# Optimization experiments

Measured on AMD Instinct MI355X. Metric: run time of the kernel, lower is better.

The kernel has to match this reference:

```python
"""Hybrid bidirectional encoder trunk (DEPTH=2 interleaved layers), applied to two request groups with the same weights.

Layer i: h = RMSNorm(x); z = h @ w_in[i] (one combined input projection) whose columns are partitioned into
  [token-mixer group (3*MIX_WIDTH) | memory cross-attention queries (XATTN_WIDTH) | SiLU gate (BRANCH_WIDTH)].
  token mixer (i mod 2):
    0: gated short convolution  B * conv3_centred(C * u)   (depthwise, width 3, bidirectional)
    1: 2-D neighbourhood attention over the (ROWS, GRID_W) token grid, min(8, ROWS) x 16 clamped window,
       learned per-head bias over the 2-D offset
  memory branch: 4-head cross-attention into RMSNorm(mem) (256 memory tokens)
  y = concat(mixer_out, memory_out) * silu(gate); x = x + y @ w_out[i].
Final RMSNorm.
Inputs:  x_prompt (BATCH, SEQ, D_MODEL), x_sample (DEC_BATCH, DEC_SEQ, D_MODEL),
         mem_prompt (BATCH, N_MEM, D_MODEL), mem_sample (DEC_BATCH, N_MEM, D_MODEL), weights.
Outputs: (y_prompt (BATCH, SEQ, D_MODEL), y_sample (DEC_BATCH, DEC_SEQ, D_MODEL)).
"""
import jax, jax.numpy as jnp
from jax import lax
import numpy as np

D_MODEL = 1024
BATCH = 4
SEQ = 8192
DEPTH = 2
DEC_BATCH = 1
DEC_SEQ = 16384

GRID_W = 64
N_MEM = 256
MIX_WIDTH = 3 * D_MODEL // 2
XATTN_WIDTH = D_MODEL // 2
BRANCH_WIDTH = MIX_WIDTH + XATTN_WIDTH
IN_WIDTH = 3 * MIX_WIDTH + XATTN_WIDTH + BRANCH_WIDTH
NA_HEAD_DIM = 64
NA_HEADS = MIX_WIDTH // NA_HEAD_DIM
XATTN_HEADS = 4
XATTN_HEAD_DIM = XATTN_WIDTH // XATTN_HEADS
CONV_WIDTH = 3
NA_WIN_H = 8
NA_WIN_W = 16
NA_QBLOCK_W = 16
NA_KBLOCK_W = NA_QBLOCK_W + NA_WIN_W
N_CONV_LAYERS = (DEPTH + 1) // 2
N_NA_LAYERS = DEPTH // 2
RMS_EPS = 1e-6
NEG_INF = -1e30


def rms_norm(x, w):
    x32 = x.astype(jnp.float32)
    y = x32 * lax.rsqrt(jnp.mean(x32 * x32, axis=-1, keepdims=True) + RMS_EPS)
    return (y * w.astype(jnp.float32)).astype(x.dtype)


def short_conv_mixer(b_gate, c_gate, u, conv_w, conv_b):
    seq = u.shape[1]
    half = CONV_WIDTH // 2
    v = jnp.pad(c_gate * u, ((0, 0), (half, half), (0, 0)))
    conv = sum(v[:, j:j + seq] * conv_w[j] for j in range(CONV_WIDTH)) + conv_b
    return b_gate * conv


def _na_column_tables():
    n_cb = GRID_W // NA_QBLOCK_W
    qcol = np.arange(GRID_W).reshape(n_cb, NA_QBLOCK_W)
    kstart = np.clip(np.arange(n_cb) * NA_QBLOCK_W - NA_WIN_W // 2, 0, GRID_W - NA_KBLOCK_W)
    kcol = kstart[:, None] + np.arange(NA_KBLOCK_W)[None, :]
    cstart = np.clip(qcol - NA_WIN_W // 2, 0, GRID_W - NA_WIN_W)
    rel = kcol[:, None, :] - cstart[:, :, None]
    valid = (rel >= 0) & (rel < NA_WIN_W)
    dx = np.clip(kcol[:, None, :] - qcol[:, :, None] + NA_WIN_W - 1, 0, 2 * NA_WIN_W - 2)
    return kcol.astype(np.int32), valid, dx.astype(np.int32)


def neighborhood_attention(q, k, v, rpb):
    bsz, seq = q.shape[0], q.shape[1]
    rows = seq // GRID_W
    win_h = min(NA_WIN_H, rows)
    n_cb = GRID_W // NA_QBLOCK_W
    kcol_np, valid_np, dx_np = _na_column_tables()
    kcol = jnp.asarray(kcol_np)
    mask = jnp.asarray(valid_np)[:, :, None, :]
    dx = jnp.asarray(dx_np)
    scale = NA_HEAD_DIM ** -0.5
    kg = k.reshape(bsz, rows, GRID_W, NA_HEADS, NA_HEAD_DIM)
    vg = v.reshape(bsz, rows, GRID_W, NA_HEADS, NA_HEAD_DIM)
    q_rows = jnp.moveaxis(q.reshape(bsz, rows, GRID_W, NA_HEADS, NA_HEAD_DIM), 1, 0)
    q_rows = q_rows.reshape(rows, bsz, n_cb, NA_QBLOCK_W, NA_HEADS, NA_HEAD_DIM)

    def one_row(args):
        r, q_r = args
        r0 = jnp.clip(r - win_h // 2, 0, rows - win_h)
        k_r = lax.dynamic_slice_in_dim(kg, r0, win_h, axis=1)
        v_r = lax.dynamic_slice_in_dim(vg, r0, win_h, axis=1)
        k_b = k_r[:, :, kcol]
        v_b = v_r[:, :, kcol]
        s = jnp.einsum('bnihd,banjhd->bhniaj', q_r, k_b).astype(jnp.float32) * scale
        dy = r0 + jnp.arange(win_h) - r + NA_WIN_H - 1
        bias = rpb[:, dy[:, None, None, None], dx[None]]
        s = s + jnp.transpose(bias, (0, 2, 3, 1, 4)).astype(jnp.float32)
        s = jnp.where(mask, s, NEG_INF)
        p = jax.nn.softmax(s.reshape(s.shape[:4] + (-1,)), axis=-1).reshape(s.shape)
        o = jnp.einsum('bhniaj,banjhd->bnihd', p.astype(v_b.dtype), v_b)
        return o.reshape(bsz, GRID_W, NA_HEADS, NA_HEAD_DIM)

    out = lax.map(one_row, (jnp.arange(rows), q_rows))
    return jnp.moveaxis(out, 0, 1).reshape(bsz, seq, NA_HEADS * NA_HEAD_DIM)


def memory_attention(q, mem_k, mem_v):
    bsz, seq = q.shape[0], q.shape[1]
    s = jnp.einsum('bshd,bmhd->bhsm', q, mem_k).astype(jnp.float32) * (XATTN_HEAD_DIM ** -0.5)
    p = jax.nn.softmax(s, axis=-1)
    o = jnp.einsum('bhsm,bmhd->bshd', p.astype(mem_v.dtype), mem_v)
    return o.reshape(bsz, seq, XATTN_WIDTH)


def _trunk(x, mem, norm_w, w_in, w_out, mem_norm_w, w_mem_kv, conv_w, conv_b, na_rpb, final_norm_w):
    bsz, seq, _ = x.shape
    splits = [MIX_WIDTH, 2 * MIX_WIDTH, 3 * MIX_WIDTH, 3 * MIX_WIDTH + XATTN_WIDTH]
    for i in range(DEPTH):
        h = rms_norm(x, norm_w[i])
        z = h @ w_in[i]
        p0, p1, p2, q_mem, gate = jnp.split(z, splits, axis=-1)
        if i % 2 == 0:
            mix = short_conv_mixer(p0, p1, p2, conv_w[i // 2], conv_b[i // 2])
        else:
            hs = (bsz, seq, NA_HEADS, NA_HEAD_DIM)
            mix = neighborhood_attention(p0.reshape(hs), p1.reshape(hs), p2.reshape(hs), na_rpb[i // 2])
        mkv = rms_norm(mem, mem_norm_w[i]) @ w_mem_kv[i]
        mk, mv = jnp.split(mkv, 2, axis=-1)
        ms = (mem.shape[0], mem.shape[1], XATTN_HEADS, XATTN_HEAD_DIM)
        xo = memory_attention(q_mem.reshape(bsz, seq, XATTN_HEADS, XATTN_HEAD_DIM), mk.reshape(ms), mv.reshape(ms))
        y = jnp.concatenate([mix, xo], axis=-1) * jax.nn.silu(gate)
        x = x + y @ w_out[i]
    return rms_norm(x, final_norm_w)


def setup_inputs(seed: int = 0) -> dict:
    key = jax.random.key(seed)
    ks = jax.random.split(key, 13)
    f32 = jnp.float32

    def nrm(k, shape, s):
        return jax.random.normal(k, shape, f32) * s

    return {
        'x_prompt': nrm(ks[0], (BATCH, SEQ, D_MODEL), 1.0),
        'x_sample': nrm(ks[1], (DEC_BATCH, DEC_SEQ, D_MODEL), 1.0),
        'mem_prompt': nrm(ks[2], (BATCH, N_MEM, D_MODEL), 1.0),
        'mem_sample': nrm(ks[3], (DEC_BATCH, N_MEM, D_MODEL), 1.0),
        'norm_w': 1.0 + nrm(ks[4], (DEPTH, D_MODEL), 0.02),
        'w_in': nrm(ks[5], (DEPTH, D_MODEL, IN_WIDTH), D_MODEL ** -0.5),
        'w_out': nrm(ks[6], (DEPTH, BRANCH_WIDTH, D_MODEL), BRANCH_WIDTH ** -0.5),
        'mem_norm_w': 1.0 + nrm(ks[7], (DEPTH, D_MODEL), 0.02),
        'w_mem_kv': nrm(ks[8], (DEPTH, D_MODEL, 2 * XATTN_WIDTH), D_MODEL ** -0.5),
        'conv_w': nrm(ks[9], (N_CONV_LAYERS, CONV_WIDTH, MIX_WIDTH), CONV_WIDTH ** -0.5),
        'conv_b': nrm(ks[10], (N_CONV_LAYERS, MIX_WIDTH), 0.02),
        'na_rpb': nrm(ks[11], (N_NA_LAYERS, NA_HEADS, 2 * NA_WIN_H - 1, 2 * NA_WIN_W - 1), 0.1),
        'final_norm_w': 1.0 + nrm(ks[12], (D_MODEL,), 0.02),
    }


def reference(x_prompt, x_sample, mem_prompt, mem_sample, norm_w, w_in, w_out, mem_norm_w, w_mem_kv,
              conv_w, conv_b, na_rpb, final_norm_w):
    y_prompt = _trunk(x_prompt, mem_prompt, norm_w, w_in, w_out, mem_norm_w, w_mem_kv,
                      conv_w, conv_b, na_rpb, final_norm_w)
    y_sample = _trunk(x_sample, mem_sample, norm_w, w_in, w_out, mem_norm_w, w_mem_kv,
                      conv_w, conv_b, na_rpb, final_norm_w)
    return (y_prompt, y_sample)
```

## Files before the change

### kernel.hip

```cpp
#include <hip/hip_runtime.h>
#include <cstdio>
#include <cstdint>
namespace pg8 {
#define PG8_LAS __attribute__((address_space(3)))
typedef unsigned short bf16_t;
typedef short bf16x8 __attribute__((ext_vector_type(8)));
typedef float f32x4 __attribute__((ext_vector_type(4)));
typedef unsigned u32x4 __attribute__((ext_vector_type(4)));
constexpr int BM = 256, BK = 64, HALF = 128, HTB = HALF * BK * 2  , STAGE_BYTES = 8 * HTB, NXCD = 8, WGM = 8;

__host__ __device__ __forceinline__ int lds_byte(int r, int c) { const int st = (r >> 4) * 2 + (c >> 5), rr = r & 15, cc = c & 31, ob = rr * 64 + cc * 2; return st * 1024 + (ob ^ (((ob >> 9) & 1) << 5)); }
__host__ __device__ __forceinline__ void stage_rc(int b, int& R, int& C) { const int st = b / 1024, sb = b % 1024, swz = sb ^ (((sb >> 9) & 1) << 5); R = (st >> 1) * 16 + swz / 64; C = (st & 1) * 32 + (swz % 64) / 2; }
__host__ __device__ __forceinline__ int perm32(int rho) { const int n = rho >> 4, i = rho & 15; return 8 * (i >> 2) + 4 * n + (i & 3); }

struct Unit { int pm, pn; };
struct Gemm { const bf16_t* A; const bf16_t* Bt; int M, N, K; };

struct StaticOrder {
    int nM, nN, nwg, G, c;
    __host__ __device__ void init(int M, int N, int G_, int c_) { nM = M / BM; nN = N / BM; nwg = nM * nN; G = G_; c = c_; }
    __host__ __device__ bool next(int i, Unit& u) const {
        const long L = (long)i * G + c; if (L >= nwg) return false;
        int wgid = (int)L; { const int q = nwg / NXCD, r = nwg % NXCD, xcd = wgid % NXCD, off = wgid / NXCD; wgid = (xcd < r ? xcd * (q + 1) : r * (q + 1) + (xcd - r) * q) + off; }
        const int nig = WGM * nN, gid = wgid / nig, fm = gid * WGM, gsz = (nM - fm) < WGM ? (nM - fm) : WGM;
// ... 417 lines not shown
}
__device__ __forceinline__ void rms_row_to_bf16(const float* xrow, const float* w, bf16* orow, int lane) {
    const GAS f32x4* xr = (const GAS f32x4*)xrow + lane; const GAS f32x4* wr = (const GAS f32x4*)w + lane;
    f32x4 v[4]; float s = 0.f;
#pragma unroll
    for (int j = 0; j < 4; ++j) { v[j] = xr[64 * j]; s += (v[j].x * v[j].x + v[j].y * v[j].y) + (v[j].z * v[j].z + v[j].w * v[j].w); }
    const float rstd = 1.f / sqrtf(wave_sum(s) * (1.f / DM) + RMS_EPS);
    GAS unsigned long long* o8 = (GAS unsigned long long*)orow + lane;
#pragma unroll
    for (int j = 0; j < 4; ++j) { const f32x4 ww = wr[64 * j];
        o8[64 * j] = (unsigned long long)pk2(v[j].x * rstd * ww.x, v[j].y * rstd * ww.y) | ((unsigned long long)pk2(v[j].z * rstd * ww.z, v[j].w * rstd * ww.w) << 32); }
}
__device__ __forceinline__ void rms_row_to_f32(const float* xrow, const float* w, float* orow, int lane) {
    const GAS f32x4* xr = (const GAS f32x4*)xrow + lane; const GAS f32x4* wr = (const GAS f32x4*)w + lane;
    f32x4 v[4]; float s = 0.f;
#pragma unroll
    for (int j = 0; j < 4; ++j) { v[j] = xr[64 * j]; s += (v[j].x * v[j].x + v[j].y * v[j].y) + (v[j].z * v[j].z + v[j].w * v[j].w); }
    const float rstd = 1.f / sqrtf(wave_sum(s) * (1.f / DM) + RMS_EPS);
    GAS f32x4* o = (GAS f32x4*)orow + lane;
#pragma unroll
    for (int j = 0; j < 4; ++j) { const f32x4 ww = wr[64 * j]; o[64 * j] = (v[j] * rstd) * ww; }
}

struct Ptrs {
    const float *xp, *xs, *memp, *mems, *norm_w, *w_in, *w_out, *mem_norm_w, *w_mem_kv, *conv_w, *conv_b, *na_rpb, *final_norm_w;
    float* out;
    bf16 *W1T, *W2T, *WKVT, *MEMN, *MKV, *HB, *Y, *Z;
    unsigned char *KIMG, *VTIMG;
    bf16 *YF, *ZX; float* EDGE;
};

__device__ __forceinline__ void phase_prep(const Ptrs& P, LAS unsigned char* lds, int gw, int NGW, int wave, int lane) {
    LAS float* scr = (LAS float*)(lds + RING_OFF + wave * 16384);
    constexpr int I_W1 = (DM / 64) * (INW / 32), I_W2 = (BRW / 64) * (DM / 32), I_KV = (DM / 64) * (DM / 32);
    constexpr int NITEMS = 2 * (I_W1 + I_W2 + I_KV);
    for (int it = gw; it < NITEMS; it += NGW) {
        int r = it;
        if (r < I_W1) { transpose_item<true>(P.w_in, DM, INW, P.W1T, scr, r, lane); continue; } r -= I_W1;
        if (r < I_W1) { transpose_item<false>(P.w_in + (size_t)DM * INW, DM, INW, P.W1T + (size_t)INW * DM, scr, r, lane); continue; } r -= I_W1;
        if (r < 2 * I_W2) { const int l = r / I_W2; transpose_item<false>(P.w_out + (size_t)l * BRW * DM, BRW, DM, P.W2T + (size_t)l * DM * BRW, scr, r % I_W2, lane); continue; } r -= 2 * I_W2;
        { const int l = r / I_KV; transpose_item<false>(P.w_mem_kv + (size_t)l * DM * DM, DM, DM, P.WKVT + (size_t)l * DM * DM, scr, r % I_KV, lane); }
    }
    for (int m = gw; m < 2 * MEMROWS; m += NGW) { const int l = m / MEMROWS, r = m % MEMROWS;
        const float* src = (r < 1024) ? P.memp + (size_t)r * DM : P.mems + (size_t)(r - 1024) * DM;
        rms_row_to_bf16(src, P.mem_norm_w + l * DM, P.MEMN + (size_t)m * DM, lane); }
    for (int m = gw; m < TOK; m += NGW) { const float* src = (m < 32768) ? P.xp + (size_t)m * DM : P.xs + (size_t)(m - 32768) * DM;
        rms_row_to_bf16(src, P.norm_w, P.HB + (size_t)m * DM, lane); }
}

__device__ __forceinline__ void phase_conv(const Ptrs& P, int chunk, int gt, int NGT) {
    const int seqlen = (chunk == 2) ? 16384 : 8192;
    const bf16* z = P.Z; bf16* y = P.Y;
    for (int it = gt; it < CH * (MIXW / 8); it += NGT) {
        const int tl = it / (MIXW / 8), cg = it % (MIXW / 8), ch = cg * 8;
        const int ts = tl % seqlen; const bool hp = ts > 0, hn = ts < seqlen - 1;
        const bf16* zr = z + (size_t)tl * INW + ch;
        const v4u p0 = *(const GAS v4u*)(zr + ZQ), p1 = *(const GAS v4u*)(zr + ZK), p2 = *(const GAS v4u*)(zr + ZV), gg = *(const GAS v4u*)(zr + ZG);
        v4u a1 = (v4u){0, 0, 0, 0}, a2 = a1, b1 = a1, b2 = a1;
        if (hp) { a1 = *(const GAS v4u*)(zr - INW + ZK); a2 = *(const GAS v4u*)(zr - INW + ZV); }
        if (hn) { b1 = *(const GAS v4u*)(zr + INW + ZK); b2 = *(const GAS v4u*)(zr + INW + ZV); }
        float cw0[8], cw1[8], cw2[8], cb[8];
#pragma unroll
        for (int j = 0; j < 8; ++j) { cw0[j] = P.conv_w[ch + j]; cw1[j] = P.conv_w[MIXW + ch + j]; cw2[j] = P.conv_w[2 * MIXW + ch + j]; cb[j] = P.conv_b[ch + j]; }
        v4u o;
#pragma unroll
        for (int w = 0; w < 4; ++w) {
            float r[2];
#pragma unroll
            for (int e = 0; e < 2; ++e) {
                const int j = 2 * w + e;
                const float vp = e ? bfhi(a1[w]) * bfhi(a2[w]) : bflo(a1[w]) * bflo(a2[w]);
                const float vc = e ? bfhi(p1[w]) * bfhi(p2[w]) : bflo(p1[w]) * bflo(p2[w]);
                const float vn = e ? bfhi(b1[w]) * bfhi(b2[w]) : bflo(b1[w]) * bflo(b2[w]);
                const float conv = vp * cw0[j] + vc * cw1[j] + vn * cw2[j] + cb[j];
                const float b = e ? bfhi(p0[w]) : bflo(p0[w]);
                const float g = e ? bfhi(gg[w]) : bflo(gg[w]);
                r[e] = b * conv * silu(g);
            }
            o[w] = pk2(r[0], r[1]);
        }
        *(GAS v4u*)(y + (size_t)tl * BRW + ch) = o;
    }
}

__device__ __forceinline__ void phase_na_naive(const Ptrs& P, int chunk, int gw, int NGW, int lane) {
    const int seqlen = (chunk == 2) ? 16384 : 8192; const int rows = seqlen / 64;
    const bf16* z = P.Z; bf16* y = P.Y; const float* rpb = P.na_rpb;
    for (int task = gw; task < CH * NAH; task += NGW) {
        const int tl = task / NAH, h = task % NAH;
        const int ss = (tl / seqlen) * seqlen, ts = tl - ss, r = ts >> 6, c = ts & 63;
        int r0 = r - 4; r0 = r0 < 0 ? 0 : (r0 > rows - 8 ? rows - 8 : r0);
        int c0 = c - 8; c0 = c0 < 0 ? 0 : (c0 > 48 ? 48 : c0);
        v4u qv[8];
        { const GAS v4u* qp = (const GAS v4u*)(z + (size_t)tl * INW + ZQ + h * 64);
#pragma unroll
          for (int i = 0; i < 8; ++i) qv[i] = qp[i]; }
        float lg[2];
#pragma unroll
        for (int u = 0; u < 2; ++u) {
            const int kk = lane + 64 * u, a = kk >> 4, j = kk & 15;
            const int kt = ss + (r0 + a) * 64 + c0 + j;
            const GAS v4u* kp = (const GAS v4u*)(z + (size_t)kt * INW + ZK + h * 64);
            float dot = 0.f;
#pragma unroll
            for (int i = 0; i < 8; ++i) { const v4u kv = kp[i];
#pragma unroll
                for (int w = 0; w < 4; ++w) dot += bflo(qv[i][w]) * bflo(kv[w]) + bfhi(qv[i][w]) * bfhi(kv[w]); }
            lg[u] = dot * 0.125f + rpb[(h * 15 + (r0 + a - r + 7)) * 31 + (c0 + j - c + 15)];
        }
        const float mx = wave_max(fmaxf(lg[0], lg[1]));
        float pe[2]; pe[0] = __expf(lg[0] - mx); pe[1] = __expf(lg[1] - mx);
        const float inv = 1.f / wave_sum(pe[0] + pe[1]);
        pe[0] *= inv; pe[1] *= inv;
        float o = 0.f;
#pragma unroll
        for (int u = 0; u < 2; ++u)
            for (int kl = 0; kl < 64; ++kl) {
                const float p = __shfl(pe[u], kl);
                const int kk = kl + 64 * u, a = kk >> 4, j = kk & 15;
                const int kt = ss + (r0 + a) * 64 + c0 + j;
                o += p * bf2f(z[(size_t)kt * INW + ZV + h * 64 + lane]);
            }
        const float g = bf2f(z[(size_t)tl * INW + ZG + h * 64 + lane]);
        y[(size_t)tl * BRW + h * 64 + lane] = (bf16)f2bf(o * silu(g));
    }
}

__device__ __forceinline__ void phase_xattn_naive(const Ptrs& P, int layer, int chunk, int gw, int NGW, int lane) {
    const bf16* z = P.Z; bf16* y = P.Y;
    for (int task = gw; task < CH * XH; task += NGW) {
        const int tl = task / XH, h = task % XH;
        const int g = chunk * CH + tl, s = (g < 32768) ? (g >> 13) : 4;
        const bf16* kb = P.MKV + ((size_t)layer * MEMROWS + s * 256) * DM + h * 128;
        const bf16* vb = kb + 512;
        v4u qv[16];
        { const GAS v4u* qp = (const GAS v4u*)(z + (size_t)tl * INW + ZQM + h * 128);
#pragma unroll
          for (int i = 0; i < 16; ++i) qv[i] = qp[i]; }
        float lg[4];
#pragma unroll
        for (int u = 0; u < 4; ++u) {
            const int key = lane + 64 * u;
            const GAS v4u* kp = (const GAS v4u*)(kb + (size_t)key * DM);
            float dot = 0.f;
#pragma unroll
            for (int i = 0; i < 16; ++i) { const v4u kv = kp[i];
#pragma unroll
                for (int w = 0; w < 4; ++w) dot += bflo(qv[i][w]) * bflo(kv[w]) + bfhi(qv[i][w]) * bfhi(kv[w]); }
            lg[u] = dot * 0.08838834764831845f;
        }
        const float mx = wave_max(fmaxf(fmaxf(lg[0], lg[1]), fmaxf(lg[2], lg[3])));
        float pe[4]; float sm = 0.f;
#pragma unroll
        for (int u = 0; u < 4; ++u) { pe[u] = __expf(lg[u] - mx); sm += pe[u]; }
        const float inv = 1.f / wave_sum(sm);
        float o0 = 0.f, o1 = 0.f;
#pragma unroll
        for (int u = 0; u < 4; ++u)
            for (int kl = 0; kl < 64; ++kl) {
                const float p = __shfl(pe[u], kl) * inv;
                const unsigned vv = *(const GAS unsigned*)(vb + (size_t)(kl + 64 * u) * DM + 2 * lane);
                o0 += p * bflo(vv); o1 += p * bfhi(vv);
            }
        const unsigned gg = *(const GAS unsigned*)(z + (size_t)tl * INW + ZG + MIXW + h * 128 + 2 * lane);
        *(GAS unsigned*)(y + (size_t)tl * BRW + MIXW + h * 128 + 2 * lane) = pk2(o0 * silu(bflo(gg)), o1 * silu(bfhi(gg)));
    }
}

__device__ __forceinline__ void phase_edgefix(const Ptrs& P, int gt, int NGT) {
    for (int it = gt; it < 192 * 2 * (MIXW / 4); it += NGT) {
        const int c4 = it % (MIXW / 4), tw = it / (MIXW / 4), which = tw & 1, pm = tw >> 1, ch = c4 * 4;
        const int t = pm * 256 + (which ? 255 : 0), tn = which ? t + 1 : t - 1;
        const bool has = which ? (tn < TOK && !((tn % 8192 == 0) && tn <= 32768)) : !((t % 8192 == 0) && t <= 32768);
        const float* eb = P.EDGE + (size_t)pm * pg8::EDGE_TILE_FLOATS + (which ? 3 * MIXW : 0) + ch;
        const f32x4 pg = *(const GAS f32x4*)(eb), yp = *(const GAS f32x4*)(eb + 2 * MIXW);
        f32x4 y = yp;
        if (has) { const int pn_ = which ? pm + 1 : pm - 1;
            const f32x4 vn = *(const GAS f32x4*)(P.EDGE + (size_t)pn_ * pg8::EDGE_TILE_FLOATS + (which ? 0 : 3 * MIXW) + MIXW + ch);
            const f32x4 w = *(const GAS f32x4*)(P.conv_w + (which ? 2 * MIXW : 0) + ch);
            y = yp + pg * w * vn; }
        typedef unsigned u32x2 __attribute__((ext_vector_type(2)));
        u32x2 o; o.x = pk2(y[0], y[1]); o.y = pk2(y[2], y[3]);
        *(GAS u32x2*)(P.YF + (size_t)t * BRW + ch) = o;
    }
}
namespace xa {
typedef short bf16x8 __attribute__((ext_vector_type(8)));
typedef float f32x16 __attribute__((ext_vector_type(16)));
typedef float f32x2_t __attribute__((ext_vector_type(2))); typedef __bf16 bf16x2_t __attribute__((ext_vector_type(2)));
typedef unsigned u32x4 __attribute__((ext_vector_type(4)));
__device__ __forceinline__ int crow(int r, int h) { return (r & 3) + 8 * (r >> 2) + 4 * h; }
__device__ __forceinline__ unsigned cvtpk(float lo, float hi) { f32x2_t v = {lo, hi}; bf16x2_t b = __builtin_convertvector(v, bf16x2_t); return __builtin_bit_cast(unsigned, b); }
__device__ __forceinline__ int pos2key16(int p) { return 8 * ((p & 7) >> 2) + 4 * (p >> 3) + (p & 3); }
constexpr int XSCR_OFF = RING_BYTES + 1024;
constexpr float C2 = 0.08838834764831845f * 1.4426950408889634f;

__device__ __forceinline__ void xattn_unit(LAS unsigned char* lds, const bf16* qsrc, int qld, const bf16* gsrc, int gld, bf16* yd, int yld, int row0, const unsigned char* kimg, const unsigned char* vtimg, int tid) {
    const int lane = tid & 63, wid = __builtin_amdgcn_readfirstlane(tid >> 6), r32 = lane & 31, hh = lane >> 5;
    { const unsigned char* src = (wid < 4 ? kimg : vtimg - 65536) + (size_t)wid * 16384 + lane * 16;
#pragma unroll
      for (int i = 0; i < 16; ++i) __builtin_amdgcn_global_load_lds((const GAS unsigned*)(src + i * 1024), (LAS unsigned*)(lds + wid * 16384 + i * 1024), 16, 0, 0); }
    bf16x8 qf[8];
    { const bf16* qp = qsrc + (size_t)(row0 + wid * 32 + r32) * qld + hh * 8;
#pragma unroll
      for (int ks = 0; ks < 8; ++ks) qf[ks] = *(const GAS bf16x8*)(qp + ks * 16); }
    asm volatile("s_waitcnt vmcnt(0)" ::: "memory");
    __syncthreads();
    f32x16 s[8];
#pragma unroll
    for (int kb = 0; kb < 8; ++kb) {
        const int key = kb * 32 + r32;
        f32x16 acc;
#pragma unroll
        for (int i = 0; i < 16; ++i) acc[i] = 0.f;
#pragma unroll
        for (int ks = 0; ks < 8; ++ks) {
            const bf16x8 a = *(const LAS bf16x8*)(lds + key * 256 + (((2 * ks + hh) ^ (key & 15)) << 4));
            acc = __builtin_amdgcn_mfma_f32_32x32x16_bf16(a, qf[ks], acc, 0, 0, 0);
        }
        s[kb] = acc;
    }
    float m = s[0][0];
#pragma unroll
    for (int kb = 0; kb < 8; ++kb)
#pragma unroll
        for (int r = 0; r < 16; ++r) m = fmaxf(m, s[kb][r]);
    m = fmaxf(m, __shfl_xor(m, 32));
    const float mc = m * C2;
    float lsum = 0.f;
#pragma unroll
    for (int kb = 0; kb < 8; ++kb)
#pragma unroll
        for (int r = 0; r < 16; ++r) { const float p = __builtin_amdgcn_exp2f(s[kb][r] * C2 - mc); s[kb][r] = p; lsum += p; }
    lsum += __shfl_xor(lsum, 32);
    __syncthreads();
    f32x16 o[4];
#pragma unroll
    for (int db = 0; db < 4; ++db)
#pragma unroll
        for (int i = 0; i < 16; ++i) o[db][i] = 0.f;
#pragma unroll
    for (int kb = 0; kb < 8; ++kb)
#pragma unroll
        for (int st = 0; st < 2; ++st) {
            u32x4 pw;
#pragma unroll
            for (int j = 0; j < 4; ++j) pw[j] = cvtpk(s[kb][8 * st + 2 * j], s[kb][8 * st + 2 * j + 1]);
            const bf16x8 pa = __builtin_bit_cast(bf16x8, pw);
            const int c = 4 * kb + 2 * st + hh;
#pragma unroll
            for (int db = 0; db < 4; ++db) {
                const int d = db * 32 + r32;
                const bf16x8 b = *(const LAS bf16x8*)(lds + 65536 + d * 512 + ((((c & 15) ^ (d & 15)) | (c & 16)) << 4));
                o[db] = __builtin_amdgcn_mfma_f32_32x32x16_bf16(pa, b, o[db], 0, 0, 0);
            }
        }
    LAS float* lsc = (LAS float*)(lds + XSCR_OFF + wid * 128);
    if (hh == 0) lsc[r32] = lsum;
    asm volatile("s_waitcnt lgkmcnt(0)" ::: "memory");
    LAS bf16* stg = (LAS bf16*)(lds + wid * 8192);
#pragma unroll
    for (int r = 0; r < 16; ++r) {
        const int q = crow(r, hh); const float rl = 1.0f / lsc[q];
#pragma unroll
        for (int db = 0; db < 4; ++db) stg[q * 128 + db * 32 + r32] = (bf16)f2bf(o[db][r] * rl);
    }
    asm volatile("s_waitcnt lgkmcnt(0)" ::: "memory");
#pragma unroll
    for (int i = 0; i < 8; ++i) {
        const int idx = i * 64 + lane, row = idx >> 4, ch = idx & 15;
        const u32x4 ov = *(const LAS u32x4*)(stg + row * 128 + ch * 8);
        const size_t grow = (size_t)(row0 + wid * 32 + row);
        const u32x4 gv = *(const GAS u32x4*)(gsrc + grow * gld + ch * 8);
        u32x4 w;
#pragma unroll
        for (int j = 0; j < 4; ++j) w[j] = pk2(bflo(ov[j]) * silu(bflo(gv[j])), bfhi(ov[j]) * silu(bfhi(gv[j])));
        *(GAS u32x4*)(yd + grow * yld + ch * 8) = w;
    }
    __syncthreads();
}
}

__device__ __forceinline__ void phase_img(const bf16* MKV, unsigned char* KIMG, unsigned char* VTIMG, int gt, int NGT) {
    for (int it = gt; it < 40 * 4096; it += NGT) {
        const int img = it >> 12, key = (it >> 4) & 255, c = it & 15, ls = img >> 2, h = img & 3;
        const v4u v = *(const GAS v4u*)(MKV + ((size_t)ls * 256 + key) * DM + h * 128 + c * 8);
        *(GAS v4u*)(KIMG + (size_t)img * 65536 + key * 256 + ((c ^ (key & 15)) << 4)) = v;
    }
    for (int it = gt; it < 40 * 4096; it += NGT) {
        const int img = it >> 12, d = (it >> 5) & 127, c = it & 31, ls = img >> 2, h = img & 3;
        const bf16* vsrc = MKV + (size_t)ls * 256 * DM + 512 + h * 128 + d;
        unsigned short e[8];
#pragma unroll
        for (int j = 0; j < 8; ++j) { const int p = c * 8 + j, key = (p & ~15) + xa::pos2key16(p & 15); e[j] = vsrc[(size_t)key * DM]; }
        v4u v; v.x = e[0] | ((unsigned)e[1] << 16); v.y = e[2] | ((unsigned)e[3] << 16); v.z = e[4] | ((unsigned)e[5] << 16); v.w = e[6] | ((unsigned)e[7] << 16);
        *(GAS v4u*)(VTIMG + (size_t)img * 65536 + d * 512 + ((((c & 15) ^ (d & 15)) | (c & 16)) << 4)) = v;
    }
}
namespace na {
typedef short bf16x8 __attribute__((ext_vector_type(8)));
typedef short s16x4 __attribute__((ext_vector_type(4)));
typedef float f32x4 __attribute__((ext_vector_type(4)));
typedef unsigned u32x4 __attribute__((ext_vector_type(4)));
constexpr int V_OFF = 61440, RPB_OFF = RING_BYTES + 2048, STG_OFF = RING_BYTES + 4096;
constexpr float LOG2E = 1.4426950408889634f, QS = 0.125f * LOG2E;
__device__ __forceinline__ int clampi(int v, int lo, int hi) { return v < lo ? lo : (v > hi ? hi : v); }
__device__ __forceinline__ s16x4 vtr(unsigned addr) { return __builtin_bit_cast(s16x4, __builtin_amdgcn_ds_read_tr16_b64_v4i16((LAS s16x4*)addr)); }
struct UnitDesc { int seqstart, rows, band, cb, h; };
#define NA_BAR() do { asm volatile("s_waitcnt lgkmcnt(0)" ::: "memory"); __builtin_amdgcn_s_barrier(); asm volatile("" ::: "memory"); } while (0)

__device__ __forceinline__ void stage_image(LAS unsigned char* lds, const bf16* z, const UnitDesc& d, int which, int wid, int lane) {
    const int lo = clampi(d.band * 8 - 4, 0, d.rows - 15), kstart = clampi(16 * d.cb - 8, 0, 32);
    const int key8 = lane >> 3, cp = lane & 7;
    const bf16* zb = z + (size_t)(d.seqstart + lo * 64 + kstart) * INW + (which ? ZV : ZK) + d.h * 64;
#pragma unroll
    for (int j = 0; j < 8; ++j) {
        const int pp = wid + 8 * j;
        if (pp < 60) {
            const int a15 = pp >> 2, key = (pp & 3) * 8 + key8, sw = key >> 1;
            const int c = which ? ((((cp >> 1) ^ (sw & 3)) << 1) | (cp & 1)) : (cp ^ (sw & 7));
            __builtin_amdgcn_global_load_lds((const GAS unsigned*)(zb + (size_t)(a15 * 64 + key) * INW + c * 8), (LAS unsigned*)(lds + which * V_OFF + pp * 1024), 16, 0, 0);
        }
    }
}

template <class Sched> __device__ __forceinline__ void na_phase(LAS unsigned char* lds, const bf16* z, bf16* y, const float* rpb, const Sched& S, int tid) {
    const int lane = tid & 63, wid = __builtin_amdgcn_readfirstlane(tid >> 6), l16 = lane & 15, g = lane >> 4;
    UnitDesc cur, nxt;
    if (!S.next(0, cur)) return;
    stage_image(lds, z, cur, 0, wid, lane); stage_image(lds, z, cur, 1, wid, lane);
    for (int ui = 0;; ++ui) {
        const bool has_next = S.next(ui + 1, nxt);
        const int r = cur.band * 8 + wid, h = cur.h, cb = cur.cb, rows = cur.rows;
        const int lo = clampi(cur.band * 8 - 4, 0, rows - 15), r0 = clampi(r - 4, 0, rows - 8), kstart = clampi(16 * cb - 8, 0, 32);
        if (tid < 465) ((LAS float*)(lds + RPB_OFF))[tid] = rpb[h * 465 + tid] * LOG2E;
        const size_t qtok = (size_t)(cur.seqstart + r * 64 + cb * 16 + l16);
        const bf16x8 qf0 = *(const GAS bf16x8*)(z + qtok * INW + ZQ + h * 64 + g * 8), qf1 = *(const GAS bf16x8*)(z + qtok * INW + ZQ + h * 64 + 32 + g * 8);
        u32x4 gv[2];
#pragma unroll
        for (int i2 = 0; i2 < 2; ++i2) { const int idx = i2 * 64 + lane, q = idx >> 3, ch = idx & 7;
            gv[i2] = *(const GAS u32x4*)(z + (size_t)(cur.seqstart + r * 64 + cb * 16 + q) * INW + ZG + h * 64 + ch * 8); }
        const int qcol = cb * 16 + l16, cs = clampi(qcol - 8, 0, 48), dyb = r0 - r + 7;
        int dxo[8]; bool vld[8];
#pragma unroll
        for (int e = 0; e < 8; ++e) { const int kcol = kstart + 16 * (e >> 2) + 4 * g + (e & 3); vld[e] = (kcol >= cs) && (kcol < cs + 16); dxo[e] = clampi(kcol - qcol + 15, 0, 30); }
        asm volatile("s_waitcnt vmcnt(0)" ::: "memory");
        NA_BAR();
        const int slot0 = r0 - lo;
        f32x4 s[8][2];
#pragma unroll
        for (int a = 0; a < 8; ++a)
#pragma unroll
            for (int cbk = 0; cbk < 2; ++cbk) {
                const int key = 16 * cbk + l16, sw = (key >> 1) & 7;
                LAS unsigned char* kb = lds + (slot0 + a) * 4096 + key * 128;
                const bf16x8 a0 = *(const LAS bf16x8*)(kb + ((g ^ sw) << 4)), a1 = *(const LAS bf16x8*)(kb + (((4 + g) ^ sw) << 4));
                f32x4 acc = (f32x4){0.f, 0.f, 0.f, 0.f};
                acc = __builtin_amdgcn_mfma_f32_16x16x32_bf16(a0, qf0, acc, 0, 0, 0);
                acc = __builtin_amdgcn_mfma_f32_16x16x32_bf16(a1, qf1, acc, 0, 0, 0);
                s[a][cbk] = acc;
            }
        NA_BAR();
        if (has_next) stage_image(lds, z, nxt, 0, wid, lane);
        const LAS float* rp = (const LAS float*)(lds + RPB_OFF);
        float m = -INFINITY;
#pragma unroll
        for (int a = 0; a < 8; ++a)
#pragma unroll
            for (int e = 0; e < 8; ++e) {
                float t = s[a][e >> 2][e & 3] * QS + rp[(a + dyb) * 31 + dxo[e]];
                t = vld[e] ? t : -INFINITY;
                s[a][e >> 2][e & 3] = t; m = fmaxf(m, t);
            }
        m = fmaxf(m, __shfl_xor(m, 16)); m = fmaxf(m, __shfl_xor(m, 32));
        float lsum = 0.f;
#pragma unroll
        for (int a = 0; a < 8; ++a)
#pragma unroll
            for (int e = 0; e < 8; ++e) { const float p = __builtin_amdgcn_exp2f(s[a][e >> 2][e & 3] - m); s[a][e >> 2][e & 3] = p; lsum += p; }
        lsum += __shfl_xor(lsum, 16); lsum += __shfl_xor(lsum, 32);
        f32x4 o[4];
#pragma unroll
        for (int db = 0; db < 4; ++db) o[db] = (f32x4){0.f, 0.f, 0.f, 0.f};
        const int qq = l16 >> 2, pq = l16 & 3, klo = 4 * g + qq;
        const unsigned vlane = (unsigned)(uintptr_t)(lds + V_OFF) + klo * 128 + 8 * pq;
        const int vsw = (klo >> 1) & 3;
#pragma unroll
        for (int a = 0; a < 8; ++a) {
            u32x4 pw; pw[0] = xa::cvtpk(s[a][0][0], s[a][0][1]); pw[1] = xa::cvtpk(s[a][0][2], s[a][0][3]); pw[2] = xa::cvtpk(s[a][1][0], s[a][1][1]); pw[3] = xa::cvtpk(s[a][1][2], s[a][1][3]);
            const bf16x8 pa = __builtin_bit_cast(bf16x8, pw);
            const unsigned vb = vlane + (slot0 + a) * 4096;
#pragma unroll
            for (int db = 0; db < 4; ++db) {
                const s16x4 vl = vtr(vb + ((db ^ vsw) << 5)), vh = vtr(vb + 2048 + ((db ^ vsw) << 5));
                const bf16x8 b = (bf16x8){vl[0], vl[1], vl[2], vl[3], vh[0], vh[1], vh[2], vh[3]};
                o[db] = __builtin_amdgcn_mfma_f32_16x16x32_bf16(pa, b, o[db], 0, 0, 0);
            }
        }
        NA_BAR();
        if (has_next) stage_image(lds, z, nxt, 1, wid, lane);
        float rl[4];
#pragma unroll
        for (int i = 0; i < 4; ++i) rl[i] = 1.0f / __shfl(lsum, 4 * g + i);
        LAS bf16* stg = (LAS bf16*)(lds + STG_OFF + wid * 2048);
#pragma unroll
        for (int db = 0; db < 4; ++db)
#pragma unroll
            for (int i = 0; i < 4; ++i) stg[(4 * g + i) * 64 + 16 * db + l16] = (bf16)f2bf(o[db][i] * rl[i]);
        asm volatile("s_waitcnt lgkmcnt(0)" ::: "memory");
#pragma unroll
        for (int i2 = 0; i2 < 2; ++i2) {
            const int idx = i2 * 64 + lane, q = idx >> 3, ch = idx & 7;
            const u32x4 ov = *(const LAS u32x4*)(stg + q * 64 + ch * 8);
            const size_t tok = (size_t)(cur.seqstart + r * 64 + cb * 16 + q);
            u32x4 w;
#pragma unroll
            for (int j = 0; j < 4; ++j) w[j] = pk2(bflo(ov[j]) * silu(bflo(gv[i2][j])), bfhi(ov[j]) * silu(bfhi(gv[i2][j])));
            *(GAS u32x4*)(y + tok * BRW + h * 64 + ch * 8) = w;
        }
        if (!has_next) break;
        cur = nxt;
    }
    __syncthreads();
}
#undef NA_BAR
struct XcdOrder {
    int G, vcu, seqlen;
    __device__ __forceinline__ bool next(int i, UnitDesc& d) const {
        const int rows = seqlen / 64, bps = rows / 8;
        int b32, h, cb;
        if (G % 8 == 0 && G >= 8) { const int per = G / 8, x = vcu / per, j = vcu % per, e = i * per + j; if (e >= 384) return false; b32 = e / 12; const int rem = e % 12; h = 3 * x + (rem >> 2); cb = rem & 3; }
        else { const int u = i * G + vcu; if (u >= 3072) return false; cb = u & 3; h = (u >> 2) % NAH; b32 = (u >> 2) / NAH; }
        d.seqstart = (b32 / bps) * seqlen; d.rows = rows; d.band = b32 % bps; d.cb = cb; d.h = h; return true;
    }
};
}
struct Args { const float* in[13]; float* out; unsigned char* ws; int ph_lo, ph_hi; };
__global__ void __launch_bounds__(NWAVES * 64, 2) fwd_kernel(Args args) {
    extern __shared__ __attribute__((aligned(16))) unsigned char lds_raw[];
    LAS unsigned char* lds = (LAS unsigned char*)lds_raw;
    volatile LAS unsigned* MISC = (volatile LAS unsigned*)(lds + MISC_OFF);
#define KARG(off) karg64<(off)>()
#define LOAD_PTRS() Ptrs P; do { unsigned char* ws_ = (unsigned char*)(GAS unsigned char*)KARG(112); \
    P.xp = (const float*)(const GAS float*)KARG(0); P.xs = (const float*)(const GAS float*)KARG(8); P.memp = (const float*)(const GAS float*)KARG(16); P.mems = (const float*)(const GAS float*)KARG(24); P.norm_w = (const float*)(const GAS float*)KARG(32); \
    P.w_in = (const float*)(const GAS float*)KARG(40); P.w_out = (const float*)(const GAS float*)KARG(48); P.mem_norm_w = (const float*)(const GAS float*)KARG(56); P.w_mem_kv = (const float*)(const GAS float*)KARG(64); P.conv_w = (const float*)(const GAS float*)KARG(72); \
    P.conv_b = (const float*)(const GAS float*)KARG(80); P.na_rpb = (const float*)(const GAS float*)KARG(88); P.final_norm_w = (const float*)(const GAS float*)KARG(96); P.out = (float*)(GAS float*)KARG(104); \
    P.W1T = (bf16*)(ws_ + WS_W1T); P.W2T = (bf16*)(ws_ + WS_W2T); P.WKVT = (bf16*)(ws_ + WS_WKVT); P.MEMN = (bf16*)(ws_ + WS_MEMN); P.MKV = (bf16*)(ws_ + WS_MKV); \
    P.HB = (bf16*)(ws_ + WS_HB); P.Y = (bf16*)(ws_ + WS_Y); P.Z = (bf16*)(ws_ + WS_Z); P.KIMG = ws_ + WS_KIMG; P.VTIMG = ws_ + WS_VTIMG; P.YF = (bf16*)(ws_ + WS_YF); P.ZX = (bf16*)(ws_ + WS_ZX); P.EDGE = (float*)(ws_ + WS_EDGE); } while (0)
    for (int u = threadIdx.x; u < (LDS_BYTES - LDSCTL_OFF) / 4; u += NWAVES * 64) ((LAS unsigned*)(lds + LDSCTL_OFF))[u] = 0u;
    __syncthreads();
    const int lo = args.ph_lo, hi = args.ph_hi;
    if (hi - lo > 1) (void)xcd_barrier_post((unsigned*)((gu32*)((GAS unsigned char*)KARG(112) + WS_CTL) + CW_BAR), MISC + 8);

    for (int ph = lo; ph < hi; ++ph) {
        int tid = threadIdx.x; asm volatile("" : "+v"(tid));
        int bx = blockIdx.x; asm volatile("" : "+s"(bx));
        int G = gridDim.x; asm volatile("" : "+s"(G));
        const int lane = tid & 63, wave = __builtin_amdgcn_readfirstlane(tid >> 6);
        const int vcu = (G % 8 == 0) ? (bx % 8) * (G / 8) + bx / 8 : bx;
        const int gw = vcu * NWAVES + wave, NGW = G * NWAVES;
        const int gt = vcu * (NWAVES * 64) + tid, NGT = G * NWAVES * 64;
        LOAD_PTRS();
        if (ph == PH_PREP) {
            phase_prep(P, lds, gw, NGW, wave, lane);
        } else if (ph == PH_MKV) {
            for (int l = 0; l < 2; ++l) {
                pg8::Gemm g{P.MEMN + (size_t)l * MEMROWS * DM, P.WKVT + (size_t)l * DM * DM, MEMROWS, DM, DM};
                pg8::StaticOrder S; S.init(MEMROWS, DM, G, (bx + 128 * l) % G);
                pg8::EpiBf16<0> E{P.MKV + (size_t)l * MEMROWS * DM, DM, nullptr, 0, 0, 1.f};
                pg8::gemm_phase<pg8::EpiBf16<0>, pg8::StaticOrder, true, true>(lds + RING_OFF, g, S, E, tid);
            }
        } else if (ph == PH_IMG) {
            phase_img(P.MKV, P.KIMG, P.VTIMG, gt, NGT);
        } else if (ph == PH_G1_0) {
            pg8::Gemm g{P.HB, P.W1T, TOK, INW, DM};
            pg8::StaticOrder S; S.init(TOK, INW, G, bx);
            pg8::EpiConv E{P.YF, P.ZX, P.EDGE, P.conv_w, P.conv_b, lds + XL_OFF};
            pg8::gemm_phase<pg8::EpiConv, pg8::StaticOrder, true, true>(lds + RING_OFF, g, S, E, tid);
        } else if (ph == PH_MIX_0) {
            phase_edgefix(P, gt, NGT);
            for (int u = vcu; u < (TOK / 256) * XH; u += G) {
                const int pm = u >> 2, h = u & 3, grow = pm * 256, seq = (grow < 32768) ? (grow >> 13) : 4, img = seq * 4 + h;
                xa::xattn_unit(lds, P.ZX + h * 128, 1024, P.ZX + 512 + h * 128, 1024, P.YF + MIXW + h * 128, BRW, grow, P.KIMG + (size_t)img * 65536, P.VTIMG + (size_t)img * 65536, tid);
            }
        } else if (ph == PH_G2_0) {
            pg8::Gemm g{P.YF, P.W2T, TOK, DM, BRW};
            pg8::StaticOrder S; S.init(TOK, DM, G, bx);
            pg8::EpiRes2 E{P.xp, P.xs, P.out, 128};
            pg8::gemm_phase<pg8::EpiRes2, pg8::StaticOrder, true, true>(lds + RING_OFF, g, S, E, tid);
        } else if (ph == PH_NORM_0) {
            for (int m = gw; m < TOK; m += NGW) rms_row_to_bf16(P.out + (size_t)m * DM, P.norm_w + DM, P.HB + (size_t)m * DM, lane);
        } else if (ph == PH_NORM_1) {
            for (int m = gw; m < TOK; m += NGW) rms_row_to_f32(P.out + (size_t)m * DM, P.final_norm_w, P.out + (size_t)m * DM, lane);
        } else {
            const int r = ph - PH_L1, chunk = r / 3, kind = r % 3;
            if (kind == 0) {
                pg8::Gemm g{P.HB + (size_t)chunk * CH * DM, P.W1T + (size_t)INW * DM, CH, INW, DM};
                pg8::StaticOrder S; S.init(CH, INW, G, bx);
                pg8::EpiBf16<0> E{P.Z, INW, nullptr, 0, 0, 1.f};
                pg8::gemm_phase<pg8::EpiBf16<0>, pg8::StaticOrder, true, true>(lds + RING_OFF, g, S, E, tid);
            } else if (kind == 1) {
                { na::XcdOrder S{G, vcu, (chunk == 2) ? 16384 : 8192}; na::na_phase(lds, P.Z, P.Y, P.na_rpb, S, tid); }
                for (int u = vcu; u < (CH / 256) * XH; u += G) {
                    const int pm = u >> 2, h = u & 3, grow = chunk * CH + pm * 256, seq = (grow < 32768) ? (grow >> 13) : 4, img = (5 + seq) * 4 + h;
                    xa::xattn_unit(lds, P.Z + ZQM + h * 128, INW, P.Z + ZG + MIXW + h * 128, INW, P.Y + MIXW + h * 128, BRW, pm * 256, P.KIMG + (size_t)img * 65536, P.VTIMG + (size_t)img * 65536, tid);
                }
            } else {
                pg8::Gemm g{P.Y, P.W2T + (size_t)DM * BRW, CH, DM, BRW};
                pg8::StaticOrder S; S.init(CH, DM, G, bx);
                pg8::EpiRes2 E{P.out + (size_t)chunk * CH * DM, P.out + (size_t)chunk * CH * DM, P.out + (size_t)chunk * CH * DM, 1 << 20};
                pg8::gemm_phase<pg8::EpiRes2, pg8::StaticOrder, true, true>(lds + RING_OFF, g, S, E, tid);
            }
        }
        if (ph + 1 < hi) { XcdBarrier bar; bar.bar = (unsigned*)((gu32*)((GAS unsigned char*)KARG(112) + WS_CTL) + CW_BAR); bar.x = xb_xcc_id(); bar.st = MISC + 8; xcd_barrier(bar); }
    }
}

extern "C" void kernel_launch(void* const* d_in, const int* in_sizes, int n_in, void* d_out, int out_size, void* d_ws, size_t ws_size, hipStream_t stream) {
    static int grid = 0;
    if (grid == 0) {
        if (n_in != 13 || out_size != TOK * DM || ws_size < WS_END) { fprintf(stderr, "kernel_launch: unexpected shapes (n_in %d out %d ws %zu)\n", n_in, out_size, ws_size); grid = -1; return; }
        int dev = 0, cus = 0, per_cu = 0;
        if (hipGetDevice(&dev) != hipSuccess || hipDeviceGetAttribute(&cus, hipDeviceAttributeMultiprocessorCount, dev) != hipSuccess) { grid = -1; return; }
        if (hipFuncSetAttribute((const void*)fwd_kernel, hipFuncAttributeMaxDynamicSharedMemorySize, LDS_BYTES) != hipSuccess) { fprintf(stderr, "kernel_launch: hipFuncSetAttribute failed\n"); grid = -1; return; }
        if (hipOccupancyMaxActiveBlocksPerMultiprocessor(&per_cu, (const void*)fwd_kernel, NWAVES * 64, LDS_BYTES) != hipSuccess || per_cu < 1) { fprintf(stderr, "kernel_launch: occupancy query says %d\n", per_cu); per_cu = 1; }
        (void)hipGetLastError();
        grid = cus;
    }
    if (grid < 0) return;
    (void)hipMemsetAsync((char*)d_ws + WS_CTL, 0, CTL_ZERO_BYTES, stream);
    Args a{};
    for (int i = 0; i < 13; ++i) a.in[i] = (const float*)d_in[i];
    a.out = (float*)d_out; a.ws = (unsigned char*)d_ws;
#if defined(PROBE_MODE)
    for (int ph = 0; ph < NPHASE; ++ph) {
        int reps = 1; const int r = ph - PH_L1, kind = r % 3;
        if (PROBE_MODE == 2 && ph == PH_G1_0) reps = PROBE_REPS;
        if (PROBE_MODE == 3 && ph == PH_MIX_0) reps = PROBE_REPS;
        if (PROBE_MODE == 4 && ph >= PH_L1 && ph < PH_NORM_1 && kind == 1) reps = PROBE_REPS;
        if (PROBE_MODE == 5 && ph == PH_G2_0) reps = PROBE_REPS;
        if (PROBE_MODE == 6 && (ph == PH_PREP || ph == PH_NORM_0)) reps = PROBE_REPS;
        if (PROBE_MODE == 7 && (ph == PH_MKV || ph == PH_IMG)) reps = PROBE_REPS;
        if (PROBE_MODE == 8 && ph >= PH_L1 && ph < PH_NORM_1 && kind == 0) reps = PROBE_REPS;
        for (int i = 0; i < reps; ++i) { a.ph_lo = ph; a.ph_hi = ph + 1; hipLaunchKernelGGL(fwd_kernel, dim3(grid), dim3(NWAVES * 64), LDS_BYTES, stream, a); }
    }
#elif MK_ONE_LAUNCH
    a.ph_lo = 0; a.ph_hi = NPHASE;
    hipLaunchKernelGGL(fwd_kernel, dim3(grid), dim3(NWAVES * 64), LDS_BYTES, stream, a);
#else
    for (int ph = 0; ph < NPHASE; ++ph) { a.ph_lo = ph; a.ph_hi = ph + 1;
        hipLaunchKernelGGL(fwd_kernel, dim3(grid), dim3(NWAVES * 64), LDS_BYTES, stream, a); }
#endif
}
```

Measured before the change: 2.463 ms.

## Fold positional bias into MFMA accumulator init and prefetch next NA unit's Q/gate

The neighbourhood-attention phase now seeds the QK MFMA accumulator from a cached LDS bias table that also encodes the window mask as -inf. The table is pre-scaled by 8 so that the single QS multiply applied after the MFMA recovers the LOG2E scaling. Up to three per-head tables are cached so they are not reloaded on every unit. This drops the per-score bias add and mask select from the softmax loop. The next unit's Q and gate vectors are also loaded during the current epilogue, and the PV MFMA operands are swapped so output staging uses packed, swizzled LDS writes; the cost is extra LDS table space, more registers and a probe flag.

```diff
diff --git a/kernel.hip b/kernel.hip
--- a/kernel.hip
+++ b/kernel.hip
@@ -743,7 +743,7 @@
 typedef short s16x4 __attribute__((ext_vector_type(4)));
 typedef float f32x4 __attribute__((ext_vector_type(4)));
 typedef unsigned u32x4 __attribute__((ext_vector_type(4)));
-constexpr int V_OFF = 61440, RPB_OFF = RING_BYTES + 2048, STG_OFF = RING_BYTES + 4096;
+constexpr int V_OFF = 61440, RPB_OFF = RING_BYTES + 2048, STG_OFF = RING_BYTES + 12288;
 constexpr float LOG2E = 1.4426950408889634f, QS = 0.125f * LOG2E;
 __device__ __forceinline__ int clampi(int v, int lo, int hi) { return v < lo ? lo : (v > hi ? hi : v); }
 __device__ __forceinline__ s16x4 vtr(unsigned addr) { return __builtin_bit_cast(s16x4, __builtin_amdgcn_ds_read_tr16_b64_v4i16((LAS s16x4*)addr)); }
@@ -765,26 +765,34 @@
     }
 }
 
-template <class Sched> __device__ __forceinline__ void na_phase(LAS unsigned char* lds, const bf16* z, bf16* y, const float* rpb, const Sched& S, int tid) {
+constexpr int TBL_FLOATS = 720, TBL_BYTES = TBL_FLOATS * 4, NEGB = 465;
+template <class Sched> __device__ __forceinline__ void na_phase(LAS unsigned char* lds, const bf16* z, bf16* y, const float* rpb, const Sched& S, int tid, int flags) {
     const int lane = tid & 63, wid = __builtin_amdgcn_readfirstlane(tid >> 6), l16 = lane & 15, g = lane >> 4;
     UnitDesc cur, nxt;
     if (!S.next(0, cur)) return;
     stage_image(lds, z, cur, 0, wid, lane); stage_image(lds, z, cur, 1, wid, lane);
+    int tabh0 = -1, tabh1 = -1, tabh2 = -1;
+    bf16x8 qf0, qf1; u32x4 gv[2];
+    { const int r = cur.band * 8 + wid; const size_t qtok = (size_t)(cur.seqstart + r * 64 + cur.cb * 16 + l16);
+      qf0 = *(const GAS bf16x8*)(z + qtok * INW + ZQ + cur.h * 64 + g * 8); qf1 = *(const GAS bf16x8*)(z + qtok * INW + ZQ + cur.h * 64 + 32 + g * 8);
+#pragma unroll
+      for (int i2 = 0; i2 < 2; ++i2) { const int idx = i2 * 64 + lane, q = idx >> 3, ch = idx & 7;
+          gv[i2] = *(const GAS u32x4*)(z + (size_t)(cur.seqstart + r * 64 + cur.cb * 16 + q) * INW + ZG + cur.h * 64 + ch * 8); } }
     for (int ui = 0;; ++ui) {
         const bool has_next = S.next(ui + 1, nxt);
         const int r = cur.band * 8 + wid, h = cur.h, cb = cur.cb, rows = cur.rows;
         const int lo = clampi(cur.band * 8 - 4, 0, rows - 15), r0 = clampi(r - 4, 0, rows - 8), kstart = clampi(16 * cb - 8, 0, 32);
-        if (tid < 465) ((LAS float*)(lds + RPB_OFF))[tid] = rpb[h * 465 + tid] * LOG2E;
-        const size_t qtok = (size_t)(cur.seqstart + r * 64 + cb * 16 + l16);
-        const bf16x8 qf0 = *(const GAS bf16x8*)(z + qtok * INW + ZQ + h * 64 + g * 8), qf1 = *(const GAS bf16x8*)(z + qtok * INW + ZQ + h * 64 + 32 + g * 8);
-        u32x4 gv[2];
-#pragma unroll
-        for (int i2 = 0; i2 < 2; ++i2) { const int idx = i2 * 64 + lane, q = idx >> 3, ch = idx & 7;
-            gv[i2] = *(const GAS u32x4*)(z + (size_t)(cur.seqstart + r * 64 + cb * 16 + q) * INW + ZG + h * 64 + ch * 8); }
+        const int slot = h % 3;
+        { const int th = (slot == 0) ? tabh0 : (slot == 1) ? tabh1 : tabh2;
+          if (th != h) {
+              LAS float* tb = (LAS float*)(lds + RPB_OFF + slot * TBL_BYTES);
+              for (int i = tid; i < TBL_FLOATS; i += NWAVES * 64) tb[i] = (i < NEGB) ? rpb[h * 465 + i] * 8.0f : -INFINITY;
+              if (slot == 0) tabh0 = h; else if (slot == 1) tabh1 = h; else tabh2 = h; } }
         const int qcol = cb * 16 + l16, cs = clampi(qcol - 8, 0, 48), dyb = r0 - r + 7;
-        int dxo[8]; bool vld[8];
-#pragma unroll
-        for (int e = 0; e < 8; ++e) { const int kcol = kstart + 16 * (e >> 2) + 4 * g + (e & 3); vld[e] = (kcol >= cs) && (kcol < cs + 16); dxo[e] = clampi(kcol - qcol + 15, 0, 30); }
+        unsigned tb_e[8];
+#pragma unroll
+        for (int e = 0; e < 8; ++e) { const int kcol = kstart + 16 * (e >> 2) + 4 * g + (e & 3); const bool v = (kcol >= cs) && (kcol < cs + 16);
+            tb_e[e] = (unsigned)(uintptr_t)(lds + RPB_OFF + slot * TBL_BYTES) + 4u * (unsigned)(v ? dyb * 31 + (kcol - qcol + 15) : NEGB); }
         asm volatile("s_waitcnt vmcnt(0)" ::: "memory");
         NA_BAR();
         const int slot0 = r0 - lo;
@@ -796,29 +804,27 @@
                 const int key = 16 * cbk + l16, sw = (key >> 1) & 7;
                 LAS unsigned char* kb = lds + (slot0 + a) * 4096 + key * 128;
                 const bf16x8 a0 = *(const LAS bf16x8*)(kb + ((g ^ sw) << 4)), a1 = *(const LAS bf16x8*)(kb + (((4 + g) ^ sw) << 4));
-                f32x4 acc = (f32x4){0.f, 0.f, 0.f, 0.f};
+                f32x4 acc;
+#pragma unroll
+                for (int i = 0; i < 4; ++i) acc[i] = *(const LAS float*)(tb_e[cbk * 4 + i] + 124 * a);
                 acc = __builtin_amdgcn_mfma_f32_16x16x32_bf16(a0, qf0, acc, 0, 0, 0);
                 acc = __builtin_amdgcn_mfma_f32_16x16x32_bf16(a1, qf1, acc, 0, 0, 0);
                 s[a][cbk] = acc;
             }
         NA_BAR();
         if (has_next) stage_image(lds, z, nxt, 0, wid, lane);
-        const LAS float* rp = (const LAS float*)(lds + RPB_OFF);
         float m = -INFINITY;
 #pragma unroll
         for (int a = 0; a < 8; ++a)
 #pragma unroll
-            for (int e = 0; e < 8; ++e) {
-                float t = s[a][e >> 2][e & 3] * QS + rp[(a + dyb) * 31 + dxo[e]];
-                t = vld[e] ? t : -INFINITY;
-                s[a][e >> 2][e & 3] = t; m = fmaxf(m, t);
-            }
+            for (int cbk = 0; cbk < 2; ++cbk) m = fmaxf(fmaxf(m, fmaxf(s[a][cbk][0], s[a][cbk][1])), fmaxf(s[a][cbk][2], s[a][cbk][3]));
         m = fmaxf(m, __shfl_xor(m, 16)); m = fmaxf(m, __shfl_xor(m, 32));
+        const float mq = m * QS;
         float lsum = 0.f;
 #pragma unroll
         for (int a = 0; a < 8; ++a)
 #pragma unroll
-            for (int e = 0; e < 8; ++e) { const float p = __builtin_amdgcn_exp2f(s[a][e >> 2][e & 3] - m); s[a][e >> 2][e & 3] = p; lsum += p; }
+            for (int e = 0; e < 8; ++e) { const float p = __builtin_amdgcn_exp2f(s[a][e >> 2][e & 3] * QS - mq); s[a][e >> 2][e & 3] = p; lsum += p; }
         lsum += __shfl_xor(lsum, 16); lsum += __shfl_xor(lsum, 32);
         f32x4 o[4];
 #pragma unroll
@@ -835,32 +841,37 @@
             for (int db = 0; db < 4; ++db) {
                 const s16x4 vl = vtr(vb + ((db ^ vsw) << 5)), vh = vtr(vb + 2048 + ((db ^ vsw) << 5));
                 const bf16x8 b = (bf16x8){vl[0], vl[1], vl[2], vl[3], vh[0], vh[1], vh[2], vh[3]};
-                o[db] = __builtin_amdgcn_mfma_f32_16x16x32_bf16(pa, b, o[db], 0, 0, 0);
+                o[db] = __builtin_amdgcn_mfma_f32_16x16x32_bf16(b, pa, o[db], 0, 0, 0);
             }
         }
         NA_BAR();
         if (has_next) stage_image(lds, z, nxt, 1, wid, lane);
-        float rl[4];
-#pragma unroll
-        for (int i = 0; i < 4; ++i) rl[i] = 1.0f / __shfl(lsum, 4 * g + i);
-        LAS bf16* stg = (LAS bf16*)(lds + STG_OFF + wid * 2048);
-#pragma unroll
-        for (int db = 0; db < 4; ++db)
-#pragma unroll
-            for (int i = 0; i < 4; ++i) stg[(4 * g + i) * 64 + 16 * db + l16] = (bf16)f2bf(o[db][i] * rl[i]);
+        bf16x8 qn0 = qf0, qn1 = qf1; u32x4 gn[2] = {gv[0], gv[1]};
+        if (has_next) { const int rn = nxt.band * 8 + wid; const size_t qtok = (size_t)(nxt.seqstart + rn * 64 + nxt.cb * 16 + l16);
+            qn0 = *(const GAS bf16x8*)(z + qtok * INW + ZQ + nxt.h * 64 + g * 8); qn1 = *(const GAS bf16x8*)(z + qtok * INW + ZQ + nxt.h * 64 + 32 + g * 8);
+#pragma unroll
+            for (int i2 = 0; i2 < 2; ++i2) { const int idx = i2 * 64 + lane, q = idx >> 3, ch = idx & 7;
+                gn[i2] = *(const GAS u32x4*)(z + (size_t)(nxt.seqstart + rn * 64 + nxt.cb * 16 + q) * INW + ZG + nxt.h * 64 + ch * 8); } }
+        const float rl = 1.0f / lsum;
+        LAS unsigned char* stg = lds + STG_OFF + wid * 2048;
+        typedef unsigned u32x2 __attribute__((ext_vector_type(2)));
+#pragma unroll
+        for (int db = 0; db < 4; ++db) { u32x2 pk; pk.x = xa::cvtpk(o[db][0] * rl, o[db][1] * rl); pk.y = xa::cvtpk(o[db][2] * rl, o[db][3] * rl);
+            *(LAS u32x2*)(stg + l16 * 128 + (((4 * db + g) ^ l16) << 3)) = pk; }
         asm volatile("s_waitcnt lgkmcnt(0)" ::: "memory");
 #pragma unroll
         for (int i2 = 0; i2 < 2; ++i2) {
             const int idx = i2 * 64 + lane, q = idx >> 3, ch = idx & 7;
-            const u32x4 ov = *(const LAS u32x4*)(stg + q * 64 + ch * 8);
+            u32x4 ov = *(const LAS u32x4*)(stg + q * 128 + (((2 * ch) ^ (q & 14)) << 3));
+            if (q & 1) ov = (u32x4){ov.z, ov.w, ov.x, ov.y};
             const size_t tok = (size_t)(cur.seqstart + r * 64 + cb * 16 + q);
             u32x4 w;
 #pragma unroll
-            for (int j = 0; j < 4; ++j) w[j] = pk2(bflo(ov[j]) * silu(bflo(gv[i2][j])), bfhi(ov[j]) * silu(bfhi(gv[i2][j])));
+            for (int j = 0; j < 4; ++j) w[j] = xa::cvtpk(bflo(ov[j]) * pg8::silu_f(bflo(gv[i2][j])), bfhi(ov[j]) * pg8::silu_f(bfhi(gv[i2][j])));
             *(GAS u32x4*)(y + tok * BRW + h * 64 + ch * 8) = w;
         }
         if (!has_next) break;
-        cur = nxt;
+        cur = nxt; qf0 = qn0; qf1 = qn1; gv[0] = gn[0]; gv[1] = gn[1];
     }
     __syncthreads();
 }
@@ -876,7 +887,7 @@
     }
 };
 }
-struct Args { const float* in[13]; float* out; unsigned char* ws; int ph_lo, ph_hi; };
+struct Args { const float* in[13]; float* out; unsigned char* ws; int ph_lo, ph_hi, flags, pad; };
 __global__ void __launch_bounds__(NWAVES * 64, 2) fwd_kernel(Args args) {
     extern __shared__ __attribute__((aligned(16))) unsigned char lds_raw[];
     LAS unsigned char* lds = (LAS unsigned char*)lds_raw;
@@ -941,7 +952,10 @@
                 pg8::EpiBf16<0> E{P.Z, INW, nullptr, 0, 0, 1.f};
                 pg8::gemm_phase<pg8::EpiBf16<0>, pg8::StaticOrder, true, true>(lds + RING_OFF, g, S, E, tid);
             } else if (kind == 1) {
-                { na::XcdOrder S{G, vcu, (chunk == 2) ? 16384 : 8192}; na::na_phase(lds, P.Z, P.Y, P.na_rpb, S, tid); }
+                { na::XcdOrder S{G, vcu, (chunk == 2) ? 16384 : 8192}; na::na_phase(lds, P.Z, P.Y, P.na_rpb, S, tid, args.flags); }
+#if defined(PROBE_MODE)
+                if (!((args.flags >> 5) & 1))
+#endif
                 for (int u = vcu; u < (CH / 256) * XH; u += G) {
                     const int pm = u >> 2, h = u & 3, grow = chunk * CH + pm * 256, seq = (grow < 32768) ? (grow >> 13) : 4, img = (5 + seq) * 4 + h;
                     xa::xattn_unit(lds, P.Z + ZQM + h * 128, INW, P.Z + ZG + MIXW + h * 128, INW, P.Y + MIXW + h * 128, BRW, pm * 256, P.KIMG + (size_t)img * 65536, P.VTIMG + (size_t)img * 65536, tid);
@@ -983,6 +997,7 @@
         if (PROBE_MODE == 6 && (ph == PH_PREP || ph == PH_NORM_0)) reps = PROBE_REPS;
         if (PROBE_MODE == 7 && (ph == PH_MKV || ph == PH_IMG)) reps = PROBE_REPS;
         if (PROBE_MODE == 8 && ph >= PH_L1 && ph < PH_NORM_1 && kind == 0) reps = PROBE_REPS;
+        if (PROBE_MODE >= 10 && ph >= PH_L1 && ph < PH_NORM_1 && kind == 1) { a.flags = PROBE_MODE - 10 + 32; a.ph_lo = ph; a.ph_hi = ph + 1; hipLaunchKernelGGL(fwd_kernel, dim3(grid), dim3(NWAVES * 64), LDS_BYTES, stream, a); a.flags = 0; }
         for (int i = 0; i < reps; ++i) { a.ph_lo = ph; a.ph_hi = ph + 1; hipLaunchKernelGGL(fwd_kernel, dim3(grid), dim3(NWAVES * 64), LDS_BYTES, stream, a); }
     }
 #elif MK_ONE_LAUNCH
```

After: 2.451 ms. Within noise of the previous version (-0.5%).
